# Performance work log

Measured on AMD Instinct MI355X. Metric: run time of the kernel, lower is better.

## Reference

```python
import jax
import jax.numpy as jnp
from jax import lax

D_MODEL = 2048
BATCH = 8
SEQ = 4096
DEPTH = 2

GRID_W = 64
CTX_LEN = 256
HEAD_DIM = 128
N_BRANCH = 4
BRANCH_W = D_MODEL // 4
POOL_WINDOWS = (2, 4, 8, 16)
POOL_GROUP = BRANCH_W // len(POOL_WINDOWS)
RWKV_HEAD = 64
RWKV_HEADS = BRANCH_W // RWKV_HEAD
DECAY_LORA = 96
ICLR_LORA = 96
GATE_LORA = 256
RWKV_SHIFT_W = 3 * BRANCH_W + 2 * DECAY_LORA + 2 * ICLR_LORA + GATE_LORA
WIN = 128
BLOCK = 128
C_QH = 4
C_KVH = 2
D_QH = 4
D_KVH = 2
ATT_W_C = (C_QH + 2 * C_KVH) * HEAD_DIM
ATT_W_D = (D_QH + 2 * D_KVH) * HEAD_DIM
IN_W = BRANCH_W + RWKV_SHIFT_W + ATT_W_C + ATT_W_D + N_BRANCH * D_MODEL
D_FF = 256 * ((8 * D_MODEL // 3 + 255) // 256)
N_MOD = 9
ROPE_THETA = 10000.0
DEEPNORM_ALPHA = (2 * DEPTH) ** 0.25
DEEPNORM_BETA = (8 * DEPTH) ** -0.25
LN_EPS = 1e-6
RMS_EPS = 1e-6
GN_EPS = 64e-5
NEG_INF = -1e30
F32 = jnp.float32


def _layer_norm(z, g, b):
    zf = z.astype(F32)
    mu = jnp.mean(zf, -1, keepdims=True)
    var = jnp.mean(jnp.square(zf - mu), -1, keepdims=True)
    return ((zf - mu) * lax.rsqrt(var + LN_EPS) * g + b).astype(z.dtype)


def _post_norm(x, y, gate, g, b):
    return _layer_norm(DEEPNORM_ALPHA * x + gate * y, g, b)


def _modulate(x, shift, scale):
    return x * (1.0 + scale) + shift


def _swiglu(h, wi, wo):
    gate, up = jnp.split(h @ wi, 2, axis=-1)
    return (jax.nn.silu(gate) * up) @ wo


def _rms_norm(u, g):
    uf = u.astype(F32)
    return (uf * lax.rsqrt(jnp.mean(uf * uf, -1, keepdims=True) + RMS_EPS) * g).astype(u.dtype)


def _axial_rope(rows):
    n = rows * GRID_W
    row = jnp.repeat(jnp.arange(rows), GRID_W).astype(F32)
    col = (jnp.arange(n) % GRID_W).astype(F32)
    n_freq = HEAD_DIM // 4
    inv = ROPE_THETA ** (-jnp.arange(n_freq, dtype=F32) / n_freq)
    ang = jnp.stack([row[:, None] * inv, col[:, None] * inv], axis=1)
    return jnp.cos(ang), jnp.sin(ang)


def _rope(x, cos, sin):
    B, S, H, _ = x.shape
    xr = x.astype(F32).reshape(B, S, H, 2, 2, HEAD_DIM // 4)
    x1, x2 = xr[..., 0, :], xr[..., 1, :]
    c = cos[None, :, None]
    s = sin[None, :, None]
    out = jnp.stack([x1 * c - x2 * s, x2 * c + x1 * s], axis=-2)
    return out.reshape(x.shape).astype(x.dtype)


def _split_in(z, b_gate):
    o1 = BRANCH_W
    o2 = o1 + RWKV_SHIFT_W
    o3 = o2 + ATT_W_C
    o4 = o3 + ATT_W_D
    gates = jax.nn.sigmoid((z[..., o4:] + b_gate).astype(F32)).astype(z.dtype)
    return z[..., :o1], z[..., o1:o2], z[..., o2:o3], z[..., o3:o4], gates


def _qkv(z, hq, hk):
    B, T, _ = z.shape
    q = z[..., :hq * HEAD_DIM].reshape(B, T, hq, HEAD_DIM)
    k = z[..., hq * HEAD_DIM:(hq + hk) * HEAD_DIM].reshape(B, T, hk, HEAD_DIM)
    v = z[..., (hq + hk) * HEAD_DIM:].reshape(B, T, hk, HEAD_DIM)
    return q, k, v


def _pool_branch(u, pool_w, pool_scale):
    B, T, _ = u.shape
    ug = u.astype(F32).reshape(B, T, len(POOL_WINDOWS), POOL_GROUP)
    cs = jnp.concatenate([jnp.zeros((B, 1) + ug.shape[2:], F32), jnp.cumsum(ug, axis=1)], axis=1)
    t = jnp.arange(T)
    means = []
    for gi, win in enumerate(POOL_WINDOWS):
        lo = jnp.clip(t - win // 2, 0, T)
        hi = jnp.clip(t + win // 2, 0, T)
        means.append((cs[:, hi, gi] - cs[:, lo, gi]) / (hi - lo).astype(F32)[None, :, None])
    pooled = jnp.stack(means, axis=2) - ug
    y = jnp.einsum('btgc,gcd->btgd', pooled, pool_w.astype(F32)).reshape(B, T, BRANCH_W)
    return (y * pool_scale).astype(u.dtype)


def _centred_shift(u, mu):
    zero = jnp.zeros_like(u[:, :1])
    prev = jnp.concatenate([zero, u[:, :-1]], axis=1)
    nxt = jnp.concatenate([u[:, 1:], zero], axis=1)
    return u + (0.5 * (prev + nxt) - u) * mu


def _heads64(u):
    return u.reshape(u.shape[:-1] + (RWKV_HEADS, RWKV_HEAD))


def _rwkv_prep(zr, p):
    B, T, _ = zr.shape
    zr = _centred_shift(zr.astype(F32), p['rwkv_mu'])
    o1, o2, o3 = BRANCH_W, 2 * BRANCH_W, 3 * BRANCH_W
    o4 = o3 + 2 * DECAY_LORA
    o5 = o4 + 2 * ICLR_LORA
    r, k, v = zr[..., :o1], zr[..., o1:o2], zr[..., o2:o3]
    wd = zr[..., o3:o4].reshape(B, T, 2, DECAY_LORA)
    ad = zr[..., o4:o5].reshape(B, T, 2, ICLR_LORA)
    gd = zr[..., o5:]
    z_w = p['rwkv_w0'] + jnp.einsum('btdr,drc->btdc', jnp.tanh(wd), p['rwkv_w2'])
    decay = jnp.exp(-jnp.exp(-jax.nn.softplus(-z_w) - 0.5))
    a = jax.nn.sigmoid(p['rwkv_a0'] + jnp.einsum('btdr,drc->btdc', ad, p['rwkv_a2']))
    g = jax.nn.sigmoid(gd) @ p['rwkv_g2']
    kk = _heads64(k * p['rwkv_kk'])
    kk = kk * lax.rsqrt(jnp.sum(kk * kk, -1, keepdims=True) + 1e-12)
    a_h = _heads64(a)
    k_rep = _heads64(k)[:, :, None] * (1.0 + (a_h - 1.0) * _heads64(p['rwkv_ka']))
    b = kk[:, :, None] * a_h
    return _heads64(r), _heads64(decay), k_rep, _heads64(v), kk, b, g


def _dirs_shared(u):
    return jnp.moveaxis(jnp.stack([u, u[:, ::-1]], 0), 2, 0)


def _dirs_split(u):
    return jnp.moveaxis(jnp.stack([u[:, :, 0], u[:, ::-1, 1]], 0), 2, 0)


def _rwkv_scan(S0, r, w, k, v, kk, b):
    def step(S, inp):
        r_t, w_t, k_t, v_t, kk_t, b_t = inp
        sk = jnp.einsum('dbhij,dbhj->dbhi', S, kk_t)
        S = S * w_t[..., None, :] - sk[..., :, None] * b_t[..., None, :] + v_t[..., :, None] * k_t[..., None, :]
        return S, jnp.einsum('dbhij,dbhj->dbhi', S, r_t)
    S, o = lax.scan(step, S0, (r, w, k, v, kk, b))
    return S, jnp.moveaxis(o, 0, 2)


def _rwkv_scan_inputs(prep):
    r, w, k_rep, v, kk, b, _ = prep
    return (_dirs_shared(r), _dirs_split(w), _dirs_split(k_rep), _dirs_shared(v), _dirs_shared(kk), _dirs_split(b))


def _rwkv_out(o, prep, p):
    r, _, k_rep, v, _, _, g = prep
    B, T = r.shape[:2]
    s = o[0] + o[1][:, ::-1]
    mu = jnp.mean(s, -1, keepdims=True)
    var = jnp.mean(jnp.square(s - mu), -1, keepdims=True)
    y = ((s - mu) * lax.rsqrt(var + GN_EPS)).reshape(B, T, BRANCH_W) * p['rwkv_gn_g'] + p['rwkv_gn_b']
    rk = _heads64(p['rwkv_rk'])
    bonus = jnp.sum(r[:, :, None] * k_rep * rk, axis=(2, 4))[..., None] * v
    return (y + bonus.reshape(B, T, BRANCH_W)) * g


def _rwkv_branch(zr_x, zr_c, p, ctx_out):
    B = zr_x.shape[0]
    prep_c = _rwkv_prep(zr_c, p)
    prep_x = _rwkv_prep(zr_x, p)
    S0 = jnp.zeros((2, B, RWKV_HEADS, RWKV_HEAD, RWKV_HEAD), F32)
    S_ctx, o_c = _rwkv_scan(S0, *_rwkv_scan_inputs(prep_c))
    _, o_x = _rwkv_scan(S_ctx, *_rwkv_scan_inputs(prep_x))
    y_x = _rwkv_out(o_x, prep_x, p).astype(zr_x.dtype)
    y_c = _rwkv_out(o_c, prep_c, p).astype(zr_c.dtype) if ctx_out else None
    return y_x, y_c


def _window_sink_attn(q, k, v, kc, vc, sink):
    B, S, Hq, Dh = q.shape
    Hk = k.shape[2]
    G = Hq // Hk
    nb = S // BLOCK
    L = kc.shape[1]
    scale = Dh ** -0.5
    qb = q.reshape(B, nb, BLOCK, Hk, G, Dh)
    pad = jnp.zeros((B, BLOCK, Hk, Dh), k.dtype)

    def band(t):
        tb = jnp.concatenate([pad, t, pad], axis=1).reshape(B, nb + 2, BLOCK, Hk, Dh)
        return jnp.concatenate([tb[:, :-2], tb[:, 1:-1], tb[:, 2:]], axis=2)

    kw, vw = band(k), band(v)
    qpos = (jnp.arange(nb) * BLOCK)[:, None, None] + jnp.arange(BLOCK)[None, :, None]
    kpos = (jnp.arange(nb) * BLOCK - BLOCK)[:, None, None] + jnp.arange(3 * BLOCK)[None, None, :]
    allowed = (jnp.abs(qpos - kpos) <= WIN) & (kpos >= 0) & (kpos < S)
    s_loc = jnp.einsum('bnqhgd,bnkhd->bnhgqk', qb, kw).astype(F32) * scale
    s_loc = jnp.where(allowed[None, :, None, None], s_loc, NEG_INF)
    s_ctx = jnp.einsum('bnqhgd,bchd->bnhgqc', qb, kc).astype(F32) * scale
    s_sink = jnp.broadcast_to(sink.astype(F32).reshape(1, 1, Hk, G, 1, 1), s_ctx.shape[:-1] + (1,))
    p = jax.nn.softmax(jnp.concatenate([s_ctx, s_loc, s_sink], axis=-1), axis=-1).astype(v.dtype)
    o = (jnp.einsum('bnhgqc,bchd->bnqhgd', p[..., :L], vc)
         + jnp.einsum('bnhgqk,bnkhd->bnqhgd', p[..., L:L + 3 * BLOCK], vw))
    return o.reshape(B, S, Hq * Dh)


def _gqa_full(q, k, v, sink):
    B, T, Hq, Dh = q.shape
    Hk = k.shape[2]
    G = Hq // Hk
    s = jnp.einsum('bqhgd,bkhd->bhgqk', q.reshape(B, T, Hk, G, Dh), k).astype(F32) * Dh ** -0.5
    if sink is not None:
        s = jnp.concatenate([s, jnp.broadcast_to(sink.astype(F32).reshape(Hk, G, 1, 1), s.shape[:-1] + (1,))], axis=-1)
    p = jax.nn.softmax(s, axis=-1)[..., :k.shape[1]].astype(v.dtype)
    return jnp.einsum('bhgqk,bkhd->bqhgd', p, v).reshape(B, T, Hq * Dh)


def _dense_block_attn(q, k, v):
    B, S, Hq, Dh = q.shape
    Hk = k.shape[2]
    G = Hq // Hk
    nb = S // BLOCK
    scale = Dh ** -0.5
    qb = jnp.moveaxis(q.reshape(B, nb, BLOCK, Hk, G, Dh), 1, 0)

    def block(qi):
        s = jnp.einsum('bqhgd,bkhd->bhgqk', qi, k).astype(F32) * scale
        p = jax.nn.softmax(s, axis=-1).astype(v.dtype)
        return jnp.einsum('bhgqk,bkhd->bqhgd', p, v)

    o = lax.map(block, qb)
    return jnp.moveaxis(o, 0, 1).reshape(B, S, Hq * Dh)


def _merge(branches, gates, w_up, w_out):
    B, T, _ = gates.shape
    g = gates.reshape(B, T, N_BRANCH, D_MODEL)
    acc = g[:, :, 0] * (branches[0] @ w_up[0])
    for i in range(1, N_BRANCH):
        acc = acc + g[:, :, i] * (branches[i] @ w_up[i])
    return acc @ w_out
# ... rest of the reference not shown
```

## Files before the change

kernel.hip:

```cpp
#include <hip/hip_runtime.h>
#include <cstdio>
#include <cstdint>

namespace pg8 {
#define PG8_LAS __attribute__((address_space(3)))
typedef unsigned short bf16_t;
typedef short bf16x8 __attribute__((ext_vector_type(8)));
typedef float f32x4 __attribute__((ext_vector_type(4)));
typedef unsigned u32x4 __attribute__((ext_vector_type(4)));
constexpr int BM = 256, BK = 64, HALF = 128, HTB = HALF * BK * 2  , STAGE_BYTES = 8 * HTB, NXCD = 8, WGM = 4;

__host__ __device__ __forceinline__ int lds_byte(int r, int c) { const int st = (r >> 4) * 2 + (c >> 5), rr = r & 15, cc = c & 31, ob = rr * 64 + cc * 2; return st * 1024 + (ob ^ (((ob >> 9) & 1) << 5)); }
__host__ __device__ __forceinline__ void stage_rc(int b, int& R, int& C) { const int st = b / 1024, sb = b % 1024, swz = sb ^ (((sb >> 9) & 1) << 5); R = (st >> 1) * 16 + swz / 64; C = (st & 1) * 32 + (swz % 64) / 2; }
__host__ __device__ __forceinline__ int perm32(int rho) { const int n = rho >> 4, i = rho & 15; return 8 * (i >> 2) + 4 * n + (i & 3); }

struct Unit { int pm, pn, half; };
struct Gemm { const bf16_t* A; const bf16_t* Bt; int M, N, K, lda; };

struct PanelOrder {
    int nM, nN, nwg, G, c, mode;
    __device__ void init(int nM_, int nN_, int G_, int c_, int mode_) { nM = nM_; nN = nN_; nwg = nM * nN; G = G_; c = c_; mode = mode_; }
    __device__ bool next(int i, Unit& u) const {
        const int full = (nwg / G) * G, T = nwg - full;
        long L = (long)i * G + c; int half = 0;
// ... 29 lines not shown
#pragma unroll
                for (int bj = 0; bj < 2; ++bj) { const f32x4 v0 = acc[ai][bj][m][0], v1 = acc[ai][bj][m][1];
                    u32x4 w; w.x = cvt_pk_bf16(v0[0], v0[1]); w.y = cvt_pk_bf16(v0[2], v0[3]); w.z = cvt_pk_bf16(v1[0], v1[1]); w.w = cvt_pk_bf16(v1[2], v1[3]);
                    *(u32x4*)(rowp + bj * HALF) = w; } } }
    }
};
struct EpiStoreP {
    static constexpr bool PERM = true, AFTER_DRAIN = false;
    bf16_t* O; int nN;
    __device__ __forceinline__ void operator()(const f32x4 (&acc)[2][2][4][2], const Unit& u, int wr, int wc, int fr, int fq) const {
        const int t = ((wr * 4 + wc) * 64) + fq * 16 + fr;
        bf16_t* base = O + ((size_t)(u.pm * nN + u.pn) * 16) * 4096 + t * 8;
#pragma unroll
        for (int ai = 0; ai < 2; ++ai) { if (u.half && u.half != ai + 1) continue;
#pragma unroll
            for (int m = 0; m < 4; ++m)
#pragma unroll
                for (int bj = 0; bj < 2; ++bj) { const f32x4 v0 = acc[ai][bj][m][0], v1 = acc[ai][bj][m][1];
                    u32x4 w; w.x = cvt_pk_bf16(v0[0], v0[1]); w.y = cvt_pk_bf16(v0[2], v0[3]); w.z = cvt_pk_bf16(v1[0], v1[1]); w.w = cvt_pk_bf16(v1[2], v1[3]);
                    *(u32x4*)(base + ((ai * 4 + m) * 2 + bj) * 4096) = w; } }
    }
};
struct EpiSwiglu {
    static constexpr bool PERM = true, AFTER_DRAIN = false;
    bf16_t* O; int ldc; int dry;
    __device__ __forceinline__ void operator()(const f32x4 (&acc)[2][2][4][2], const Unit& u, int wr, int wc, int fr, int fq) const {
        const int row0 = u.pm * BM + wr * 64 + fr, col0 = u.pn * HALF + wc * 32 + 8 * fq;
#pragma unroll
        for (int ai = 0; ai < 2; ++ai) { if (u.half && u.half != ai + 1) continue;
#pragma unroll
            for (int m = 0; m < 4; ++m) { bf16_t* rowp = O + (size_t)(row0 + ai * HALF + m * 16) * ldc + col0;
                float o[8];
#pragma unroll
                for (int n = 0; n < 2; ++n)
#pragma unroll
                    for (int j = 0; j < 4; ++j) { const float gt = acc[ai][0][m][n][j], up = acc[ai][1][m][n][j]; o[n * 4 + j] = gt * fast_sigmoid(gt) * up; }
                u32x4 w; w.x = cvt_pk_bf16(o[0], o[1]); w.y = cvt_pk_bf16(o[2], o[3]); w.z = cvt_pk_bf16(o[4], o[5]); w.w = cvt_pk_bf16(o[6], o[7]);
                if (!dry) *(u32x4*)rowp = w; else asm volatile("" :: "v"(w)); } }
    }
};
struct EpiResid {
    static constexpr bool PERM = true, AFTER_DRAIN = false;
    _Float16* X;
    const float* gate;
    float alpha, scale; int dry;
    const float* stats; const float* lg; const float* lb;
    __device__ __forceinline__ void operator()(const f32x4 (&acc)[2][2][4][2], const Unit& u, int wr, int wc, int fr, int fq) const {
        typedef float f32x2 __attribute__((ext_vector_type(2))); typedef _Float16 f16x4 __attribute__((ext_vector_type(4))); typedef _Float16 f16x8 __attribute__((ext_vector_type(8)));
        const int b = u.pm / 17, p = u.pm - b * 17, bi = (p == 0) ? 8 : b;
        _Float16* dst = X + (size_t)u.pm * BM * 2048;
        const int rl0 = wr * 64 + fr, col0 = u.pn * BM + wc * 32 + 8 * fq;
        const float* gp = gate + (size_t)bi * 9 * 2048 + col0;
        const float* stp = stats + 2 * (size_t)(u.pm * BM + rl0);
#pragma unroll
        for (int bj = 0; bj < 2; ++bj) { const int co = bj * HALF;
            const f32x4 gv0 = *(const f32x4*)(gp + co) * scale, lgv0 = *(const f32x4*)(lg + col0 + co), lbv0 = *(const f32x4*)(lb + col0 + co);
            const f32x4 gv1 = *(const f32x4*)(gp + co + 4) * scale, lgv1 = *(const f32x4*)(lg + col0 + co + 4), lbv1 = *(const f32x4*)(lb + col0 + co + 4);
#pragma unroll
            for (int ai = 0; ai < 2; ++ai) { if (u.half && u.half != ai + 1) continue;
#pragma unroll
                for (int m = 0; m < 4; ++m) { const unsigned off = (unsigned)(rl0 + ai * HALF + m * 16) * 2048u + (unsigned)(col0 + co);
                    const f32x2 stv = *(const f32x2*)(stp + 2 * (ai * HALF + m * 16)); const f16x8 raw = *(const f16x8*)(dst + off);
                    const f32x4 v0 = __builtin_convertvector(__builtin_shufflevector(raw, raw, 0, 1, 2, 3), f32x4), v1 = __builtin_convertvector(__builtin_shufflevector(raw, raw, 4, 5, 6, 7), f32x4);
                    const f32x4 r0 = ((v0 - stv.x) * stv.y * lgv0 + lbv0) * alpha + gv0 * acc[ai][bj][m][0];
                    const f32x4 r1 = ((v1 - stv.x) * stv.y * lgv1 + lbv1) * alpha + gv1 * acc[ai][bj][m][1];
                    const f16x4 h0 = __builtin_convertvector(r0, f16x4), h1 = __builtin_convertvector(r1, f16x4);
                    const f16x8 rh_ = __builtin_shufflevector(h0, h1, 0, 1, 2, 3, 4, 5, 6, 7); if (!dry) *(f16x8*)(dst + off) = rh_; else asm volatile("" :: "v"(rh_)); }
                asm volatile("" ::: "memory"); } }
    }
};
struct EpiGate {
    static constexpr bool PERM = true, AFTER_DRAIN = false;
    bf16_t* ACCF; bf16_t* ACCP0; bf16_t* ACCP1; const bf16_t* U; const float* bias; int first; int lastb; int dry;
    __device__ __forceinline__ void operator()(const f32x4 (&acc)[2][2][4][2], const Unit& u, int wr, int wc, int fr, int fq) const {
        const int row0 = u.pm * BM + wr * 64 + fr, col0 = u.pn * BM + wc * 32 + 8 * fq;
        const int t = ((wr * 4 + wc) * 64) + fq * 16 + fr, k = u.pm * 8 + u.pn;
        const bf16_t* ub = U + (size_t)k * 65536 + t * 8;
        bf16_t* pb = (k < 544 ? ACCP0 + (size_t)k * 65536 : ACCP1 + (size_t)(k - 544) * 65536) + t * 8;
        f32x4 bv[2][2];
#pragma unroll
        for (int bj = 0; bj < 2; ++bj)
#pragma unroll
            for (int n = 0; n < 2; ++n) bv[bj][n] = *(const f32x4*)(bias + col0 + bj * HALF + 4 * n);
        const bool lz = lastb != 0; const unsigned keep = first ? 0u : 0xffffffffu;
        const int oSA = lz ? HALF * 2048 : 8 * 4096, oSM = lz ? 16 * 2048 : 2 * 4096, oSB = lz ? HALF : 4096; bf16_t* ob0 = lz ? ACCF + (size_t)row0 * 2048 + col0 : pb;
#pragma unroll
        for (int ai = 0; ai < 2; ++ai) { if (u.half && u.half != ai + 1) continue;
            u32x4 uq[4][2], pq[4][2];
#pragma unroll
            for (int m = 0; m < 4; ++m)
#pragma unroll
                for (int bj = 0; bj < 2; ++bj) { const int off = ((ai * 4 + m) * 2 + bj) * 4096; uq[m][bj] = *(const u32x4*)(ub + off); pq[m][bj] = *(const u32x4*)(pb + off); }
#pragma unroll
            for (int m = 0; m < 4; ++m)
#pragma unroll
                for (int bj = 0; bj < 2; ++bj) {
                    const u32x4 uv = uq[m][bj]; u32x4 pv = pq[m][bj]; pv.x &= keep; pv.y &= keep; pv.z &= keep; pv.w &= keep;
                    const f32x4 g0 = acc[ai][bj][m][0] + bv[bj][0], g1 = acc[ai][bj][m][1] + bv[bj][1];
                    float o[8];
                    o[0] = bf_lo(pv.x) + fast_sigmoid(g0[0]) * bf_lo(uv.x); o[1] = bf_hi(pv.x) + fast_sigmoid(g0[1]) * bf_hi(uv.x);
                    o[2] = bf_lo(pv.y) + fast_sigmoid(g0[2]) * bf_lo(uv.y); o[3] = bf_hi(pv.y) + fast_sigmoid(g0[3]) * bf_hi(uv.y);
                    o[4] = bf_lo(pv.z) + fast_sigmoid(g1[0]) * bf_lo(uv.z); o[5] = bf_hi(pv.z) + fast_sigmoid(g1[1]) * bf_hi(uv.z);
                    o[6] = bf_lo(pv.w) + fast_sigmoid(g1[2]) * bf_lo(uv.w); o[7] = bf_hi(pv.w) + fast_sigmoid(g1[3]) * bf_hi(uv.w);
                    u32x4 w; w.x = cvt_pk_bf16(o[0], o[1]); w.y = cvt_pk_bf16(o[2], o[3]); w.z = cvt_pk_bf16(o[4], o[5]); w.w = cvt_pk_bf16(o[6], o[7]);
                    if (!dry) *(u32x4*)(ob0 + (ai * oSA + m * oSM + bj * oSB)) = w; else asm volatile("" :: "v"(w)); }
            asm volatile("" ::: "memory"); }
    }
};

template <class Epi, class Sched, bool ALIGN_EPI = false, bool SP2 = false>
__device__ __forceinline__ void gemm_phase(PG8_LAS unsigned char* lds, const Gemm g, const Sched& S, const Epi& E) {
    int tid_ = threadIdx.x; asm volatile("" : "+v"(tid_));
    float zz_ = 0.f; asm volatile("" : "+v"(zz_));
    const int tid = tid_, wid = __builtin_amdgcn_readfirstlane(tid >> 6), lane = tid & 63, wr = wid >> 2, wc = wid & 3, fr = lane & 15, fq = lane >> 4;
    const int K = g.K, nt = K / BK;
    unsigned voffA[2], voffB[2];
#pragma unroll
    for (int i = 0; i < 2; ++i) { int R, C; stage_rc(tid * 16 + i * 8192, R, C); const int Rb = Epi::PERM ? ((R & ~31) + perm32(R & 31)) : R;
        voffA[i] = (unsigned)(R * g.lda + C) * 2u; voffB[i] = (unsigned)(Rb * K + C) * 2u; }
    const size_t kstep = (size_t)(BK * 2);
    const size_t hstepB = (size_t)HALF * K * 2, hstepA = (size_t)HALF * g.lda * 2;
// ... 64 lines not shown
            PG8_LDB(B1, 0, 1); PG8_STAGE(PG8_SB(0, 0), b2, voffB);
            PG8_BAR; PG8_WAIT_L(0); PG8_MMA(0, 1, At, B1); PG8_BAR;
            PG8_LDA(At, 0, 1); PG8_STAGE(PG8_SA(0, 0), a2, voffA);
            PG8_BAR; PG8_WAIT_L(0); PG8_MMA(1, 0, At, B0); PG8_BAR; PG8_SCHED;
            PG8_STAGE(PG8_SB(0, 1), b2 + hstepB, voffB);
            PG8_WAIT_V(6); PG8_BAR; PG8_MMA(1, 1, At, B1); PG8_BAR;
            PG8_LDB(B0, 1, 0); PG8_SCHED; PG8_LDA(At, 1, 0); PG8_STAGE(PG8_SA(0, 1), a2 + hstepA, voffA);
            PG8_WAIT_L(8); PG8_BAR; PG8_WAIT_L(0); PG8_MMA(0, 0, At, B0); PG8_BAR; PG8_SCHED;
            PG8_LDB(B1, 1, 1); PG8_STAGE(PG8_SB(1, 0), b3, voffB);
            PG8_BAR; PG8_WAIT_L(0); PG8_MMA(0, 1, At, B1); PG8_BAR;
            PG8_LDA(At, 1, 1); PG8_STAGE(PG8_SA(1, 0), a3, voffA);
            PG8_BAR; PG8_WAIT_L(0); PG8_MMA(1, 0, At, B0); PG8_BAR; PG8_SCHED;
            PG8_STAGE(PG8_SB(1, 1), b3 + hstepB, voffB);
            PG8_WAIT_V(6); PG8_BAR; PG8_MMA(1, 1, At, B1); PG8_BAR;
            }
        }
        } else {
        for (int t = 0; t < nt; t += 2) {
            const bool last = (t == nt - 2);
            const char* a1 = cA + (size_t)(t + 1) * kstep;
            const char* a2 = last ? nA : cA + (size_t)(t + 2) * kstep; const char* b2 = last ? nB : cB + (size_t)(t + 2) * kstep;
            const char* a3 = a2 + kstep; const char* b3 = b2 + kstep;
            if (last && has_next) S.a_ready(nxt);
            if constexpr (SP2) {
            PG8_LDB(B0, 0, 0); PG8_LDB(B1, 0, 1); PG8_SCHED; PG8_LDA(At, 0, 0); PG8_STAGE(PG8_SA(1, 1), a1 + hstepA, voffA);
            PG8_WAIT_V(8); PG8_WAIT_L(0); PG8_BAR; if (cur.half != 2) { PG8_MMA(0, 0, At, B0); PG8_MMA(0, 1, At, B1); } PG8_BAR; PG8_SCHED;
            PG8_LDA(At, 0, 1); PG8_STAGE(PG8_SB(0, 0), b2, voffB); PG8_STAGE(PG8_SB(0, 1), b2 + hstepB, voffB); PG8_STAGE(PG8_SA(0, 0), a2, voffA);
            PG8_WAIT_V(8); PG8_WAIT_L(0); PG8_BAR; if (cur.half != 1) { PG8_MMA(1, 0, At, B0); PG8_MMA(1, 1, At, B1); } PG8_BAR; PG8_SCHED;
            PG8_LDB(B0, 1, 0); PG8_LDB(B1, 1, 1); PG8_SCHED; PG8_LDA(At, 1, 0); PG8_STAGE(PG8_SA(0, 1), a2 + hstepA, voffA);
            PG8_WAIT_V(8); PG8_WAIT_L(0); PG8_BAR; if (cur.half != 2) { PG8_MMA(0, 0, At, B0); PG8_MMA(0, 1, At, B1); } PG8_BAR; PG8_SCHED;
            PG8_LDA(At, 1, 1); PG8_STAGE(PG8_SB(1, 0), b3, voffB); PG8_STAGE(PG8_SB(1, 1), b3 + hstepB, voffB); PG8_STAGE(PG8_SA(1, 0), a3, voffA);
            PG8_WAIT_V(8); PG8_WAIT_L(0); PG8_BAR; if (cur.half != 1) { PG8_MMA(1, 0, At, B0); PG8_MMA(1, 1, At, B1); } PG8_BAR; PG8_SCHED;
            } else {
            PG8_LDB(B0, 0, 0); PG8_SCHED; PG8_LDA(At, 0, 0); PG8_STAGE(PG8_SA(1, 1), a1 + hstepA, voffA);
            PG8_WAIT_L(8); PG8_BAR; PG8_WAIT_L(0); PG8_MMA(0, 0, At, B0); PG8_BAR; PG8_SCHED;
            PG8_LDB(B1, 0, 1); PG8_STAGE(PG8_SB(0, 0), b2, voffB);
            PG8_BAR; PG8_WAIT_L(0); PG8_MMA(0, 1, At, B1); PG8_BAR;
            PG8_LDA(At, 0, 1); PG8_STAGE(PG8_SA(0, 0), a2, voffA);
            PG8_BAR; PG8_WAIT_L(0); PG8_MMA(1, 0, At, B0); PG8_BAR; PG8_SCHED;
            PG8_STAGE(PG8_SB(0, 1), b2 + hstepB, voffB);
            PG8_WAIT_V(6); PG8_BAR; PG8_MMA(1, 1, At, B1); PG8_BAR;
            PG8_LDB(B0, 1, 0); PG8_SCHED; PG8_LDA(At, 1, 0); PG8_STAGE(PG8_SA(0, 1), a2 + hstepA, voffA);
            PG8_WAIT_L(8); PG8_BAR; PG8_WAIT_L(0); PG8_MMA(0, 0, At, B0); PG8_BAR; PG8_SCHED;
            PG8_LDB(B1, 1, 1); PG8_STAGE(PG8_SB(1, 0), b3, voffB);
            PG8_BAR; PG8_WAIT_L(0); PG8_MMA(0, 1, At, B1); PG8_BAR;
            PG8_LDA(At, 1, 1); PG8_STAGE(PG8_SA(1, 0), a3, voffA);
            PG8_BAR; PG8_WAIT_L(0); PG8_MMA(1, 0, At, B0); PG8_BAR; PG8_SCHED;
            PG8_STAGE(PG8_SB(1, 1), b3 + hstepB, voffB);
            PG8_WAIT_V(6); PG8_BAR; PG8_MMA(1, 1, At, B1); PG8_BAR;
            }
        }
        }
        if constexpr (ALIGN_EPI) { if (wr == 0) PG8_BAR; }
        if constexpr (!Epi::AFTER_DRAIN) { E(acc, cur, wr, wc, fr, fq); S.done(cur); }
        if (!has_next) break;
#pragma unroll
        for (int a = 0; a < 2; ++a)
#pragma unroll
            for (int b = 0; b < 2; ++b)
#pragma unroll
                for (int m = 0; m < 4; ++m)
#pragma unroll
                    for (int n = 0; n < 2; ++n) acc[a][b][m][n] = (f32x4){zz_, zz_, zz_, zz_};
        cur = nxt; cA = nA; cB = nB; ++ui;
        if constexpr (ALIGN_EPI) { if (wr == 1) PG8_BAR; }
    }
    PG8_WAIT_V(0);
    if constexpr (!ALIGN_EPI) { if (wr == 0) PG8_BAR; }
    PG8_BAR;
    if constexpr (Epi::AFTER_DRAIN) { E.fused(acc, cur, wr, wc, fr, fq, lds, wid, lane); S.done(cur); }
#undef PG8_SA
#undef PG8_SB
#undef PG8_STAGE
#undef PG8_LDA
#undef PG8_LDB
#undef PG8_MMA
#undef PG8_WAIT_V
#undef PG8_WAIT_L
#undef PG8_BAR
#undef PG8_SCHED
}
}

namespace att {
typedef unsigned short bf16;
using bf16x8 = __attribute__((ext_vector_type(8))) short;
using s16x4  = __attribute__((ext_vector_type(4))) short;
using f32x16 = __attribute__((ext_vector_type(16))) float;
using u32x4  = __attribute__((ext_vector_type(4))) unsigned;
constexpr int D = 128, NW = 8, QBLK = 32, KVBLK = 64;
constexpr float SCALE = 0.088388347648318440f;
constexpr float THR = 8.f;
#ifndef ATT_SDEPTH
#define ATT_SDEPTH 1
#endif
constexpr int LDZ = 4864;
constexpr size_t SHM_V = KVBLK * D * 2, SHM_K = KVBLK * D * 2, SHM_ATTN = 2 * SHM_V + 2 * SHM_K + NW * 64 * 4;
#define KSWZ(row, colB) ((row) * 256 + ((colB) ^ (((row) & 7) << 4)))
#define SBAR() __builtin_amdgcn_sched_barrier(0)
__device__ __forceinline__ int crow(int r, int hi) { return (r & 3) + 8 * (r >> 2) + 4 * hi; }
__device__ __forceinline__ unsigned cvtpk(float lo, float hi) { unsigned r; asm volatile("v_cvt_pk_bf16_f32 %0, %1, %2" : "=v"(r) : "v"(lo), "v"(hi)); return r; }

__device__ __forceinline__ void band_mask(f32x16& p0, f32x16& p1, int rel0, int hi) {
#pragma unroll
    for (int r = 0; r < 16; ++r) { const int d0 = rel0 + crow(r, hi), d1 = d0 + 32;
        if (d0 > 128 || d0 < -128) p0[r] = -1e30f;
        if (d1 > 128 || d1 < -128) p1[r] = -1e30f; }
// ... 107 lines not shown
        SBAR(); qkt(pA0, pA1, K_lds, qr, r32, hi); MASK(pA0, pA1, j + 1);
        finishSM(pB0, pB1, alB, l_reg, pa0, pa1, pa2, pa3); SBAR();
        if (SDEPTH == 1 || j + 3 < NT) SLOAD(SE, j + 1 + SDEPTH); SBAR();
        pv_d0(o, vb0 + (int)SHM_V, pa0, pa1, pa2, pa3); partialSM(pA0, pA1, m_reg, mnA, alA);
        __syncthreads(); SWAIT(); SWRITE(1, SO);
        RESC(alA); __syncthreads();
    }
    SBAR(); qkt(pB0, pB1, (bf16*)((char*)K_lds + SHM_K), qr, r32, hi); MASK(pB0, pB1, NT - 1);
    finishSM(pA0, pA1, alA, l_reg, pa0, pa1, pa2, pa3); SBAR();
    pv_d0(o, vb0, pa0, pa1, pa2, pa3); partialSM(pB0, pB1, m_reg, mnB, alB);
    __syncthreads(); RESC(alB);
    finishSM(pB0, pB1, alB, l_reg, pa0, pa1, pa2, pa3); SBAR();
    pv_d0(o, vb0 + (int)SHM_V, pa0, pa1, pa2, pa3);
    if (hi == 0) li_l[r32] = l_reg; asm volatile("s_waitcnt lgkmcnt(0)" ::: "memory");
    float rli[16];
#pragma unroll
    for (int r = 0; r < 16; ++r) rli[r] = __builtin_amdgcn_rcpf(li_l[crow(r, hi)]);
    bf16* Ow = Ob + (long)(wid * QBLK) * LDZ;
#pragma unroll
    for (int r = 0; r < 16; ++r) { const int orow = crow(r, hi);
#pragma unroll
        for (int d0 = 0; d0 < 4; d0 += 2) { const unsigned w = cvtpk(o[d0][r] * rli[r], o[d0 + 1][r] * rli[r]);
            if (!dry) { Ow[(long)orow * LDZ + d0 * 32 + r32] = (bf16)(w & 0xffffu); Ow[(long)orow * LDZ + (d0 + 1) * 32 + r32] = (bf16)(w >> 16); } else asm volatile("" :: "v"(w)); } }
    __syncthreads();
#undef KROW
#undef SLOAD
#undef SWRITE
#undef SWAIT
#undef RESC
#undef MASK
}
#undef KSWZ
#undef SBAR
}

constexpr int DM = 2048, NBATCH = 8, SEQ = 4096, CTXL = 256, SA = 4352, TOK = NBATCH * SA, NPAN = TOK / 256, DFF = 5632;
constexpr int NZ = 4864;
constexpr int ZC_POOL = 0, ZC_RWKV = 512, ZC_WIN = 2688, ZC_DENSE = 3712, ZC_PAD = 4736;
constexpr int INW = 12928;
constexpr int NMOD = 9 * DM;
constexpr float LN_EPS = 1e-6f, RMS_EPS = 1e-6f, GN_EPS = 64e-5f;
constexpr float DN_ALPHA = 1.4142135623730951f;

constexpr size_t MiB = 1u << 20;
constexpr size_t WS_CTL = 0, CTL_ZERO_BYTES = 64 * 1024;
constexpr size_t WS_ROPE = 1 * MiB;
constexpr size_t WS_MOD = 2 * MiB;
constexpr size_t WS_STATS = 3584 * 1024;
constexpr size_t WS_IDLN = 3904 * 1024;
constexpr size_t WS_WB = 4 * MiB;
constexpr size_t WS_X = 76 * MiB;
constexpr size_t WS_BON = (76 + 136) * MiB;
constexpr size_t WS_WB2 = (76 + 140) * MiB;
constexpr size_t WS_WB4 = (76 + 206) * MiB;
constexpr size_t WS_H = 348 * MiB;
constexpr size_t WS_R = 484 * MiB;
constexpr size_t PLANE = (size_t)TOK * 512 * 2;
constexpr size_t R_MID = 0;
constexpr size_t R_MODP = 0;
constexpr size_t R_Z = 0;
constexpr size_t R_POOL = 323 * MiB, R_O0 = R_POOL + PLANE, R_O1 = R_O0 + PLANE, R_RWR = R_O1 + PLANE;
constexpr size_t R_RWK = R_RWR + PLANE, R_RWV = R_RWK + PLANE, R_RWKK = R_RWV + PLANE, R_RWA0 = R_RWKK + PLANE, R_RWA1 = R_RWA0 + PLANE, R_RWG = R_RWA1 + PLANE;
constexpr size_t R_RWW0 = R_RWG + PLANE, R_RWW1 = R_RWW0 + 2 * PLANE;
constexpr size_t R_UBUF = R_RWW0, R_ACC = R_RWK;
constexpr size_t R_END = R_RWW1 + 2 * PLANE;
constexpr size_t WS_END = WS_R + R_END;
static_assert(R_UBUF + 4 * PLANE <= R_END && R_ACC + 4 * PLANE <= R_RWA1 + PLANE && PLANE == 34 * MiB && (size_t)TOK * NZ * 2 <= R_POOL && (size_t)TOK * DFF * 2 <= R_END, "workspace map");
constexpr size_t WB_WI = 0, WB_WO = (size_t)2 * DFF * DM * 2;
constexpr size_t WB_WIN = 0, WB_WG = (size_t)NZ * DM * 2, WB_WUP = WB_WG + (size_t)8192 * DM * 2, WB_WOUT = WB_WUP + (size_t)4 * DM * 512 * 2;
constexpr size_t WB_POOLW = WB_WOUT + (size_t)DM * DM * 2, WB_W2T = WB_POOLW + 4 * 128 * 128 * 2, WB_A2T = WB_W2T + 2 * 512 * 96 * 2, WB_G2T = WB_A2T + 2 * 512 * 96 * 2, WB_MIX_END = WB_G2T + 512 * 256 * 2;
static_assert(WB_MIX_END <= 72 * MiB && WB_WO + (size_t)DM * DFF * 2 <= 72 * MiB, "weight buffer");

constexpr int RING_BYTES = 131072;
constexpr int LDSCTL_OFF = RING_BYTES, MISC_OFF = LDSCTL_OFF + 320;
constexpr int LDS_BYTES = 147456;
constexpr int NWAVES = 8, NTHR = 512;

#define GAS __attribute__((address_space(1)))
#define LAS __attribute__((address_space(3)))
typedef unsigned short bf16;
typedef unsigned v4u __attribute__((ext_vector_type(4)));
typedef unsigned v2u __attribute__((ext_vector_type(2)));
typedef float f32x4 __attribute__((ext_vector_type(4)));
typedef float f32x16 __attribute__((ext_vector_type(16)));
typedef short bf16x8 __attribute__((ext_vector_type(8)));
#define LDS_WAIT() asm volatile("s_waitcnt lgkmcnt(0)" ::: "memory")

typedef float f32x2_t_ __attribute__((ext_vector_type(2))); typedef __bf16 bf16x2_t_ __attribute__((ext_vector_type(2)));
__device__ __forceinline__ unsigned pk2(float lo, float hi) { const f32x2_t_ v = {lo, hi}; const bf16x2_t_ b = __builtin_convertvector(v, bf16x2_t_); return __builtin_bit_cast(unsigned, b); }
__device__ __forceinline__ unsigned f2bf(float f) { return pk2(f, f) & 0xffffu; }
__device__ __forceinline__ float bflo(unsigned w) { return __uint_as_float(w << 16); }
__device__ __forceinline__ float bfhi(unsigned w) { return __uint_as_float(w & 0xffff0000u); }
__device__ __forceinline__ void unpack8(const v4u w, float (&f)[8]) { f[0] = bflo(w.x); f[1] = bfhi(w.x); f[2] = bflo(w.y); f[3] = bfhi(w.y); f[4] = bflo(w.z); f[5] = bfhi(w.z); f[6] = bflo(w.w); f[7] = bfhi(w.w); }
__device__ __forceinline__ v4u pack8(const float (&f)[8]) { v4u w; w.x = pk2(f[0], f[1]); w.y = pk2(f[2], f[3]); w.z = pk2(f[4], f[5]); w.w = pk2(f[6], f[7]); return w; }
__device__ __forceinline__ float sigmoidf_(float x) { return __builtin_amdgcn_rcpf(1.0f + __expf(-x)); }

#define XB_TMO      128
#define XB_XCNT(j)  (256  + 64 * (j))
#define XB_XSUB(j)  (1280 + 64 * (j))
#define XB_XGEN(j)  (2304 + 64 * (j))
#define XB_TOP      3328
#define XB_TOPGEN   3392
#define XCD_BAR_WORDS 3456
#define XB_SPIN_CAP (1u << 22)

__device__ __forceinline__ unsigned xb_ld(unsigned* p)              { return __hip_atomic_load(p, __ATOMIC_RELAXED, __HIP_MEMORY_SCOPE_AGENT); }
__device__ __forceinline__ unsigned xb_add(unsigned* p, unsigned v) { return __hip_atomic_fetch_add(p, v, __ATOMIC_RELAXED, __HIP_MEMORY_SCOPE_AGENT); }
// ... 594 lines not shown
#endif
#ifndef REP_ATT
#define REP_ATT 1
#endif
#ifndef REP_SCAN
#define REP_SCAN 1
#endif
#ifndef REP_RWO
#define REP_RWO 1
#endif
#ifndef REP_U
#define REP_U 1
#endif
#ifndef REP_G
#define REP_G 1
#endif
#ifndef REP_WOUT
#define REP_WOUT 1
#endif
#define REPEAT(N) for (int rep_ = 0; rep_ < (N); ++rep_) { const int dry = (rep_ + 1 < (N)) ? 1 : 0; (void)dry; if (rep_) __syncthreads();
#define REPEAT_END }

#define PH_BEGIN { GAS unsigned char* wsg_ = (GAS unsigned char*)args.ws; asm volatile("" : "+s"(wsg_)); unsigned char* ws = (unsigned char*)wsg_;     \
    int tid_ = threadIdx.x; asm volatile("" : "+v"(tid_)); \
    Frame F; F.lds = lds; F.tid = tid_; F.lane = tid_ & 63; F.wave = __builtin_amdgcn_readfirstlane(tid_ >> 6); { int g_ = gridDim.x; asm volatile("" : "+s"(g_)); F.G = g_; } F.bid = blockIdx.x; \
    PG8_LAS unsigned char* ldsl = (PG8_LAS unsigned char*)lds; unsigned char* R = ws + WS_R; unsigned char* WB = ws + WS_WB; float* MOD = (float*)(ws + WS_MOD); _Float16* X = (_Float16*)(ws + WS_X); bf16* H = (bf16*)(ws + WS_H); float* STATS = (float*)(ws + WS_STATS); (void)STATS; \
    const float* modl = MOD + (size_t)l * 9 * NMOD; (void)ldsl; (void)R; (void)WB; (void)X; (void)H; (void)modl; (void)F;
#define GRID_BARRIER() do { GAS unsigned char* wsbg_ = (GAS unsigned char*)args.ws; asm volatile("" : "+s"(wsbg_)); unsigned char* wsb_ = (unsigned char*)wsbg_; XcdBarrier b_; b_.bar = (unsigned*)(wsb_ + WS_CTL); b_.x = xb_xcc_id(); b_.st = (volatile LAS unsigned*)((PG8_LAS unsigned char*)lds + MISC_OFF + 32); xcd_barrier(b_); } while (0)
#define PH_END } GRID_BARRIER();
#define MIXPTRS() MixPtrs P; P.Z = (bf16*)(R + R_Z); P.POOL = (bf16*)(R + R_POOL); P.O0 = (bf16*)(R + R_O0); P.O1 = (bf16*)(R + R_O1); P.RWR = (bf16*)(R + R_RWR); P.RWK = (bf16*)(R + R_RWK); P.RWV = (bf16*)(R + R_RWV); \
    P.RWKK = (bf16*)(R + R_RWKK); P.RWA0 = (bf16*)(R + R_RWA0); P.RWA1 = (bf16*)(R + R_RWA1); P.RWG = (bf16*)(R + R_RWG); P.RWW0 = (float*)(R + R_RWW0); P.RWW1 = (float*)(R + R_RWW1); P.BON = (float*)(ws + WS_BON);

__global__ void __launch_bounds__(NTHR, 2) fwd_kernel(Args args) {
    extern __shared__ __attribute__((aligned(16))) unsigned char lds[];
    {
        PG8_LAS unsigned char* ldsl0 = (PG8_LAS unsigned char*)lds;
        for (int u = threadIdx.x; u < (LDS_BYTES - LDSCTL_OFF) / 4; u += NTHR) ((LAS unsigned*)(ldsl0 + LDSCTL_OFF))[u] = 0u;
    }
    __syncthreads();
    (void)xcd_barrier_post((unsigned*)(args.ws + WS_CTL), (volatile LAS unsigned*)((PG8_LAS unsigned char*)lds + MISC_OFF + 32));

    { const int l = 0;
      PH_BEGIN REPEAT(REP_MOD) mod_partial(F, args, (float*)(R + R_MODP)); rope_table(F, (float*)(ws + WS_ROPE), (float*)(ws + WS_IDLN)); convert_ffn(F, args.in[I_F1WI], args.in[I_F1WO], WB, F.bid, F.G); REPEAT_END PH_END
      PH_BEGIN mod_reduce(F, args, (const float*)(R + R_MODP), MOD); PH_END
      PH_BEGIN modulate_input(F, args, MOD, H, X, STATS); PH_END }

#pragma unroll 1
    for (int l = 0; l < 2; ++l) {
        const bool last = (l == 1);
#pragma unroll 1
        for (int f = 0; f < 2; ++f) {
            const int mode = (last && f == 1) ? 1 : 0, nM = mode ? 128 : NPAN;
            PH_BEGIN
              const unsigned char* wbf = ws + ((f == 0) ? ((l == 1 && F.G >= 256) ? WS_WB4 : WS_WB) : WS_WB2);
              pg8::Gemm g{H, (const bf16*)(wbf + WB_WI), TOK, 2 * DFF, DM, DM}; pg8::PanelOrder S; S.init(nM, 2 * DFF / 256, F.G, F.bid, mode);
              REPEAT(REP_WI) pg8::EpiSwiglu E{(bf16*)(R + R_MID), DFF, dry}; pg8::gemm_phase<pg8::EpiSwiglu, pg8::PanelOrder, true, true>(ldsl, g, S, E); REPEAT_END
            PH_END
            PH_BEGIN
              const unsigned char* wbf = ws + ((f == 0) ? ((l == 1 && F.G >= 256) ? WS_WB4 : WS_WB) : WS_WB2);
              pg8::Gemm g{(const bf16*)(R + R_MID), (const bf16*)(wbf + WB_WO), TOK, DM, DFF, DFF}; pg8::PanelOrder S; S.init(nM, DM / 256, F.G, F.bid, mode);
              const bool first = (l == 0 && f == 0);
              const int pli = f == 0 ? (l * 3 - 1) : (l * 3 + 1);
              const float* lg_ = first ? (const float*)(ws + WS_IDLN) : args.in[I_LNG] + pli * DM; const float* lb_ = first ? (const float*)(ws + WS_IDLN) + DM : args.in[I_LNB] + pli * DM;
              REPEAT(REP_WO) pg8::EpiResid E{X, modl + (f == 0 ? 2 : 8) * DM, DN_ALPHA, 0.5f, dry, STATS, lg_, lb_};
              pg8::gemm_phase<pg8::EpiResid, pg8::PanelOrder, true, true>(ldsl, g, S, E); REPEAT_END
            PH_END
            PH_BEGIN
              const int li = f == 0 ? 0 : 2; const float* g_ = args.in[I_LNG] + (l * 3 + li) * DM; const float* b_ = args.in[I_LNB] + (l * 3 + li) * DM;
              REPEAT(REP_LN)
              if (f == 0) { ln_pass(F, X, STATS, g_, b_, modl, 3, H, nullptr, false, dry); convert_mix(F, args, l, WB, 0, F.bid, F.G); }
              else if (!last) { ln_pass(F, X, STATS, g_, b_, modl + (size_t)9 * NMOD, 0, H, nullptr, false, dry); if (F.G < 256) convert_ffn(F, args.in[I_F1WI] + (size_t)(l + 1) * DM * 2 * DFF, args.in[I_F1WO] + (size_t)(l + 1) * DFF * DM, WB, F.bid, F.G); }
              else ln_pass(F, X, STATS, g_, b_, nullptr, 0, nullptr, args.out, true, dry);
              REPEAT_END
            PH_END
            if (f == 0) {
                const int mmode = last ? 1 : 0, mM = last ? 128 : NPAN;
                PH_BEGIN
                  pg8::Gemm g{H, (const bf16*)(WB + WB_WIN), TOK, NZ, DM, DM}; pg8::PanelOrder S; S.init(NPAN, NZ / 256, F.G, F.bid, 0); pg8::EpiStore E{(bf16*)(R + R_Z), NZ};
                  REPEAT(REP_WIN) pg8::gemm_phase<pg8::EpiStore, pg8::PanelOrder, true, true>(ldsl, g, S, E); REPEAT_END
                PH_END
                PH_BEGIN
                  MIXPTRS();
#pragma unroll 1
                  REPEAT(REP_PREP) for (int ti = F.bid; ti < NBATCH * (SA / 32); ti += F.G) prep_tile<32>(F, args, l, P, WB, (const float*)(ws + WS_ROPE), ti, dry, 2); REPEAT_END
                  if (F.G < 256) { for (int ti = F.bid; ti < NBATCH * 68; ti += F.G) prep_tile<64>(F, args, l, P, WB, (const float*)(ws + WS_ROPE), ti, 0, 1); }
                  { const int rem = (NBATCH * (SA / 32)) % F.G;
                    __syncthreads(); if (rem == 0) convert_mix(F, args, l, WB, 1, F.bid, F.G); else if (F.bid >= rem) convert_mix(F, args, l, WB, 1, F.bid - rem, F.G - rem); }
                PH_END
                PH_BEGIN
                  MIXPTRS();
                  const int nu = last ? 1024 : 1088;
                  const bool split = (F.G >= 256);
                  const int nsc = split ? 128 : F.G, nat = split ? F.G - 128 : F.G, ia = split ? F.bid - 128 : F.bid;
                  if (!split || F.bid >= 128) {
#pragma unroll 1
                    REPEAT(REP_ATT) for (int u = ia; u < nu; u += nat) attention_unit(F, args, l, (bf16*)(R + R_Z), u, dry); REPEAT_END
                    if (split) { __syncthreads();
#pragma unroll 1
                      for (int ti = ia; ti < NBATCH * 68; ti += nat) prep_tile<64>(F, args, l, P, WB, (const float*)(ws + WS_ROPE), ti, 0, 1);
                      convert_ffn(F, args.in[I_F2WI] + (size_t)l * DM * 2 * DFF, args.in[I_F2WO] + (size_t)l * DFF * DM, ws + WS_WB2, ia, nat); }
                  }
                  if (!split || F.bid < 128) {
#pragma unroll 1
                    REPEAT(REP_SCAN) for (int u = F.bid; u < 128; u += nsc) scan_unit(F, args, l, P, u); REPEAT_END
                  }
                PH_END
                PH_BEGIN
                  MIXPTRS();
                  REPEAT(REP_RWO) rwkv_out(F, args, l, P, last, dry); REPEAT_END
                PH_END
#pragma unroll 1
                for (int i2 = 0; i2 < 8; ++i2) {
                    const int i = i2 >> 1;
                    PH_BEGIN
                      if ((i2 & 1) == 0) {
                        const bf16* Ai = i == 0 ? (const bf16*)(R + R_POOL) : i == 1 ? (const bf16*)(R + R_RWR) : i == 2 ? (const bf16*)(R + R_Z) + ZC_WIN : (const bf16*)(R + R_Z) + ZC_DENSE; const int lda = i < 2 ? 512 : NZ;
                        pg8::Gemm g{Ai, (const bf16*)(WB + WB_WUP) + (size_t)i * DM * 512, TOK, DM, 512, lda}; pg8::PanelOrder S; S.init(mM, DM / 256, F.G, F.bid, mmode); pg8::EpiStoreP E{(bf16*)(R + R_UBUF), DM / 256};
                        REPEAT(REP_U) pg8::gemm_phase<pg8::EpiStoreP, pg8::PanelOrder, true, true>(ldsl, g, S, E); REPEAT_END
                      } else {
                        pg8::Gemm g{H, (const bf16*)(WB + WB_WG) + (size_t)i * DM * DM, TOK, DM, DM, DM}; pg8::PanelOrder S; S.init(mM, DM / 256, F.G, F.bid, mmode);
                        REPEAT(REP_G) pg8::EpiGate E{(bf16*)(R + R_ACC), (bf16*)(R + R_O0), (bf16*)(R + R_RWA1), (const bf16*)(R + R_UBUF), args.in[I_BGATE] + (size_t)l * 4 * DM + i * DM, i == 0 ? 1 : 0, i == 3 ? 1 : 0, dry};
                        pg8::gemm_phase<pg8::EpiGate, pg8::PanelOrder, true, true>(ldsl, g, S, E); REPEAT_END
                      }
                    }
                    asm volatile("s_waitcnt vmcnt(0)" ::: "memory"); __syncthreads();
                }
                PH_BEGIN
                  if (!last && F.G >= 256 && F.bid >= 128) convert_ffn(F, args.in[I_F1WI] + (size_t)(l + 1) * DM * 2 * DFF, args.in[I_F1WO] + (size_t)(l + 1) * DFF * DM, ws + WS_WB4, F.bid - 128, F.G - 128);
                }
                GRID_BARRIER();
                PH_BEGIN
                  pg8::Gemm g{(const bf16*)(R + R_ACC), (const bf16*)(WB + WB_WOUT), TOK, DM, DM, DM}; pg8::PanelOrder S; S.init(mM, DM / 256, F.G, F.bid, mmode);
                  REPEAT(REP_WOUT) pg8::EpiResid E{X, modl + 5 * DM, DN_ALPHA, 1.0f, dry, STATS, args.in[I_LNG] + (l * 3) * DM, args.in[I_LNB] + (l * 3) * DM};
                  pg8::gemm_phase<pg8::EpiResid, pg8::PanelOrder, true, true>(ldsl, g, S, E); REPEAT_END
                PH_END
                PH_BEGIN
                  const float* g_ = args.in[I_LNG] + (l * 3 + 1) * DM; const float* b_ = args.in[I_LNB] + (l * 3 + 1) * DM;
                  REPEAT(REP_LN) ln_pass(F, X, STATS, g_, b_, modl, 6, H, nullptr, last, dry);
                  if (F.G < 256) convert_ffn(F, args.in[I_F2WI] + (size_t)l * DM * 2 * DFF, args.in[I_F2WO] + (size_t)l * DFF * DM, ws + WS_WB2, F.bid, F.G); REPEAT_END
                PH_END
            }
        }
    }
}

extern "C" void kernel_launch(void* const* d_in, const int* in_sizes, int n_in, void* d_out, int out_size, void* d_ws, size_t ws_size, hipStream_t stream) {
    static int grid = 0;
    if (grid == 0) {
        if (n_in != 32 || in_sizes[0] != NBATCH * SEQ * DM || out_size != NBATCH * SEQ * DM || ws_size < WS_END) {
            fprintf(stderr, "kernel_launch: shape / workspace mismatch (n_in %d, in0 %d, out %d, ws %zu, need %zu); nothing launched\n", n_in, n_in > 0 ? in_sizes[0] : -1, out_size, ws_size, (size_t)WS_END); grid = -1; return; }
        int dev = 0, cus = 0, per_cu = 0;
        if (hipGetDevice(&dev) != hipSuccess || hipDeviceGetAttribute(&cus, hipDeviceAttributeMultiprocessorCount, dev) != hipSuccess) { grid = -1; return; }
        if (hipFuncSetAttribute((const void*)fwd_kernel, hipFuncAttributeMaxDynamicSharedMemorySize, LDS_BYTES) != hipSuccess) { fprintf(stderr, "kernel_launch: hipFuncSetAttribute failed\n"); grid = -1; return; }
        if (hipOccupancyMaxActiveBlocksPerMultiprocessor(&per_cu, (const void*)fwd_kernel, NTHR, LDS_BYTES) != hipSuccess || per_cu < 1) fprintf(stderr, "kernel_launch: occupancy query reports %d\n", per_cu);
        (void)hipGetLastError();
        grid = cus;
    }
    if (grid < 0) return;
    if (hipMemsetAsync((char*)d_ws + WS_CTL, 0, CTL_ZERO_BYTES, stream) != hipSuccess) return;
    Args a{};
    for (int i = 0; i < 32; ++i) a.in[i] = (const float*)d_in[i];
    a.out = (float*)d_out; a.ws = (unsigned char*)d_ws;
    hipLaunchKernelGGL(fwd_kernel, dim3(grid), dim3(NTHR), LDS_BYTES, stream, a);
}
```

Measured before the change: 15.66 ms.

## Batch residual epilogue loads and move next-layer FFN weight conversion to LN phase

The residual epilogue now issues all stats and residual loads for both halves before doing any arithmetic, so memory latency overlaps instead of serializing per row. An empty asm barrier on the fragment indices is added, likely to keep the compiler from rematerializing or hoisting address math into the main loop. The separate convert_ffn of the next layer's FFN1 weights into the WB4 buffer, which overlapped the gate GEMMs on spare blocks, is removed. That conversion now always runs in the post-FFN2 LN phase into WB, which drops a buffer but puts conversion on the critical path after the LN. The batched loads raise register pressure in the epilogue.

```diff
diff --git a/kernel.hip b/kernel.hip
--- a/kernel.hip
+++ b/kernel.hip
@@ -105,21 +105,39 @@
         const int rl0 = wr * 64 + fr, col0 = u.pn * BM + wc * 32 + 8 * fq;
         const float* gp = gate + (size_t)bi * 9 * 2048 + col0;
         const float* stp = stats + 2 * (size_t)(u.pm * BM + rl0);
+#define RESID_ROW(ai_, m_, stv_, raw_) do { \
+            const f32x4 v0 = __builtin_convertvector(__builtin_shufflevector(raw_, raw_, 0, 1, 2, 3), f32x4), v1 = __builtin_convertvector(__builtin_shufflevector(raw_, raw_, 4, 5, 6, 7), f32x4); \
+            const f32x4 r0 = ((v0 - stv_.x) * stv_.y * lgv0 + lbv0) * alpha + gv0 * acc[ai_][bj][m_][0]; \
+            const f32x4 r1 = ((v1 - stv_.x) * stv_.y * lgv1 + lbv1) * alpha + gv1 * acc[ai_][bj][m_][1]; \
+            const f16x4 h0 = __builtin_convertvector(r0, f16x4), h1 = __builtin_convertvector(r1, f16x4); \
+            const f16x8 rh_ = __builtin_shufflevector(h0, h1, 0, 1, 2, 3, 4, 5, 6, 7); \
+            const unsigned off_ = (unsigned)(rl0 + (ai_) * HALF + (m_) * 16) * 2048u + (unsigned)(col0 + co); \
+            if (!dry) *(f16x8*)(dst + off_) = rh_; else asm volatile("" :: "v"(rh_)); } while (0)
 #pragma unroll
         for (int bj = 0; bj < 2; ++bj) { const int co = bj * HALF;
             const f32x4 gv0 = *(const f32x4*)(gp + co) * scale, lgv0 = *(const f32x4*)(lg + col0 + co), lbv0 = *(const f32x4*)(lb + col0 + co);
             const f32x4 gv1 = *(const f32x4*)(gp + co + 4) * scale, lgv1 = *(const f32x4*)(lg + col0 + co + 4), lbv1 = *(const f32x4*)(lb + col0 + co + 4);
-#pragma unroll
-            for (int ai = 0; ai < 2; ++ai) { if (u.half && u.half != ai + 1) continue;
-#pragma unroll
-                for (int m = 0; m < 4; ++m) { const unsigned off = (unsigned)(rl0 + ai * HALF + m * 16) * 2048u + (unsigned)(col0 + co);
-                    const f32x2 stv = *(const f32x2*)(stp + 2 * (ai * HALF + m * 16)); const f16x8 raw = *(const f16x8*)(dst + off);
-                    const f32x4 v0 = __builtin_convertvector(__builtin_shufflevector(raw, raw, 0, 1, 2, 3), f32x4), v1 = __builtin_convertvector(__builtin_shufflevector(raw, raw, 4, 5, 6, 7), f32x4);
-                    const f32x4 r0 = ((v0 - stv.x) * stv.y * lgv0 + lbv0) * alpha + gv0 * acc[ai][bj][m][0];
-                    const f32x4 r1 = ((v1 - stv.x) * stv.y * lgv1 + lbv1) * alpha + gv1 * acc[ai][bj][m][1];
-                    const f16x4 h0 = __builtin_convertvector(r0, f16x4), h1 = __builtin_convertvector(r1, f16x4);
-                    const f16x8 rh_ = __builtin_shufflevector(h0, h1, 0, 1, 2, 3, 4, 5, 6, 7); if (!dry) *(f16x8*)(dst + off) = rh_; else asm volatile("" :: "v"(rh_)); }
-                asm volatile("" ::: "memory"); } }
+            if (u.half == 0) {
+                f32x2 stv[2][4]; f16x8 raw[2][4];
+#pragma unroll
+                for (int ai = 0; ai < 2; ++ai)
+#pragma unroll
+                    for (int m = 0; m < 4; ++m) { stv[ai][m] = *(const f32x2*)(stp + 2 * (ai * HALF + m * 16)); raw[ai][m] = *(const f16x8*)(dst + (unsigned)(rl0 + ai * HALF + m * 16) * 2048u + (unsigned)(col0 + co)); }
+#pragma unroll
+                for (int ai = 0; ai < 2; ++ai)
+#pragma unroll
+                    for (int m = 0; m < 4; ++m) RESID_ROW(ai, m, stv[ai][m], raw[ai][m]);
+            } else {
+#pragma unroll
+                for (int ai = 0; ai < 2; ++ai) { if (u.half != ai + 1) continue;
+                    f32x2 stv[4]; f16x8 raw[4];
+#pragma unroll
+                    for (int m = 0; m < 4; ++m) { stv[m] = *(const f32x2*)(stp + 2 * (ai * HALF + m * 16)); raw[m] = *(const f16x8*)(dst + (unsigned)(rl0 + ai * HALF + m * 16) * 2048u + (unsigned)(col0 + co)); }
+#pragma unroll
+                    for (int m = 0; m < 4; ++m) RESID_ROW(ai, m, stv[m], raw[m]); }
+            }
+            asm volatile("" ::: "memory"); }
+#undef RESID_ROW
     }
 };
 struct EpiGate {
@@ -290,7 +308,8 @@
         }
         }
         if constexpr (ALIGN_EPI) { if (wr == 0) PG8_BAR; }
-        if constexpr (!Epi::AFTER_DRAIN) { E(acc, cur, wr, wc, fr, fq); S.done(cur); }
+        if constexpr (!Epi::AFTER_DRAIN) { int fr_e = fr, fq_e = fq; asm volatile("" : "+v"(fr_e), "+v"(fq_e));
+            E(acc, cur, wr, wc, fr_e, fq_e); S.done(cur); }
         if (!has_next) break;
 #pragma unroll
         for (int a = 0; a < 2; ++a)
@@ -504,7 +523,6 @@
 constexpr size_t WS_X = 76 * MiB;
 constexpr size_t WS_BON = (76 + 136) * MiB;
 constexpr size_t WS_WB2 = (76 + 140) * MiB;
-constexpr size_t WS_WB4 = (76 + 206) * MiB;
 constexpr size_t WS_H = 348 * MiB;
 constexpr size_t WS_R = 484 * MiB;
 constexpr size_t PLANE = (size_t)TOK * 512 * 2;
@@ -1205,12 +1223,12 @@
         for (int f = 0; f < 2; ++f) {
             const int mode = (last && f == 1) ? 1 : 0, nM = mode ? 128 : NPAN;
             PH_BEGIN
-              const unsigned char* wbf = ws + ((f == 0) ? ((l == 1 && F.G >= 256) ? WS_WB4 : WS_WB) : WS_WB2);
+              const unsigned char* wbf = (f == 0) ? WB : ws + WS_WB2;
               pg8::Gemm g{H, (const bf16*)(wbf + WB_WI), TOK, 2 * DFF, DM, DM}; pg8::PanelOrder S; S.init(nM, 2 * DFF / 256, F.G, F.bid, mode);
               REPEAT(REP_WI) pg8::EpiSwiglu E{(bf16*)(R + R_MID), DFF, dry}; pg8::gemm_phase<pg8::EpiSwiglu, pg8::PanelOrder, true, true>(ldsl, g, S, E); REPEAT_END
             PH_END
             PH_BEGIN
-              const unsigned char* wbf = ws + ((f == 0) ? ((l == 1 && F.G >= 256) ? WS_WB4 : WS_WB) : WS_WB2);
+              const unsigned char* wbf = (f == 0) ? WB : ws + WS_WB2;
               pg8::Gemm g{(const bf16*)(R + R_MID), (const bf16*)(wbf + WB_WO), TOK, DM, DFF, DFF}; pg8::PanelOrder S; S.init(nM, DM / 256, F.G, F.bid, mode);
               const bool first = (l == 0 && f == 0);
               const int pli = f == 0 ? (l * 3 - 1) : (l * 3 + 1);
@@ -1222,7 +1240,7 @@
               const int li = f == 0 ? 0 : 2; const float* g_ = args.in[I_LNG] + (l * 3 + li) * DM; const float* b_ = args.in[I_LNB] + (l * 3 + li) * DM;
               REPEAT(REP_LN)
               if (f == 0) { ln_pass(F, X, STATS, g_, b_, modl, 3, H, nullptr, false, dry); convert_mix(F, args, l, WB, 0, F.bid, F.G); }
-              else if (!last) { ln_pass(F, X, STATS, g_, b_, modl + (size_t)9 * NMOD, 0, H, nullptr, false, dry); if (F.G < 256) convert_ffn(F, args.in[I_F1WI] + (size_t)(l + 1) * DM * 2 * DFF, args.in[I_F1WO] + (size_t)(l + 1) * DFF * DM, WB, F.bid, F.G); }
+              else if (!last) { ln_pass(F, X, STATS, g_, b_, modl + (size_t)9 * NMOD, 0, H, nullptr, false, dry); convert_ffn(F, args.in[I_F1WI] + (size_t)(l + 1) * DM * 2 * DFF, args.in[I_F1WO] + (size_t)(l + 1) * DFF * DM, WB, F.bid, F.G); }
               else ln_pass(F, X, STATS, g_, b_, nullptr, 0, nullptr, args.out, true, dry);
               REPEAT_END
             PH_END
@@ -1278,9 +1296,6 @@
                     }
                     asm volatile("s_waitcnt vmcnt(0)" ::: "memory"); __syncthreads();
                 }
-                PH_BEGIN
-                  if (!last && F.G >= 256 && F.bid >= 128) convert_ffn(F, args.in[I_F1WI] + (size_t)(l + 1) * DM * 2 * DFF, args.in[I_F1WO] + (size_t)(l + 1) * DFF * DM, ws + WS_WB4, F.bid - 128, F.G - 128);
-                }
                 GRID_BARRIER();
                 PH_BEGIN
                   pg8::Gemm g{(const bf16*)(R + R_ACC), (const bf16*)(WB + WB_WOUT), TOK, DM, DM, DM}; pg8::PanelOrder S; S.init(mM, DM / 256, F.G, F.bid, mmode);
```

After: 15.58 ms (median of 2 runs). About the same (-0.5%).
